# Kernel tuning notes

Hardware: AMD Instinct MI355X
Metric: run time of the kernel (lower is better)

## Reference

```python
"""Hybrid streaming-encoder trunk: DEPTH post-norm (DeepNorm) residual layers, each with
(1) a parallel-head-group token mixer (GLA chunked gated linear attention group + short
gated depthwise-conv group) sharing one combined input projection and one output
projection, and (2) a PEER product-key single-neuron expert channel mixer. Both sub-layers
are modulated per sequence by a conditioning vector c through adaLN shift/scale/gate.
All token mixing is chunk-causal with CHUNK = 64.

Inputs:  x (BATCH, SEQ, D_MODEL) float32, c (BATCH, D_MODEL) float32, per-layer weights
         stacked on a leading DEPTH axis.
Output:  (BATCH, SEQ, D_MODEL).
"""
import jax, jax.numpy as jnp
from jax import lax
import numpy as np

D_MODEL = 2048
BATCH = 8
SEQ = 2048
DEPTH = 4

CHUNK = 64
MIX_WIDTH = D_MODEL
GLA_WIDTH = D_MODEL // 2
GLA_HEADS = 4
GLA_KEY_WIDTH = GLA_WIDTH // 2
GLA_DK = GLA_KEY_WIDTH // GLA_HEADS
GLA_DV = GLA_WIDTH // GLA_HEADS
GLA_GATE_RANK = 16
GLA_GATE_TAU = 16.0
CONV_WIDTH = MIX_WIDTH - GLA_WIDTH
CONV_K = 3
IN_PROJ_WIDTH = 2 * GLA_KEY_WIDTH + 2 * GLA_WIDTH + GLA_GATE_RANK + 3 * CONV_WIDTH
PEER_HEADS = 8
N_KEYS = 128
N_EXPERTS = N_KEYS * N_KEYS
PEER_TOPK = 16
PEER_QDIM = 256
PEER_HALF = PEER_QDIM // 2
PEER_TOKEN_BLOCK = 128
DEEPNORM_ALPHA = (2.0 * DEPTH) ** 0.25
DEEPNORM_BETA = (8.0 * DEPTH) ** -0.25
EPS = 1e-5


def layer_norm(x, g, b):
    xf = x.astype(jnp.float32)
    mu = jnp.mean(xf, axis=-1, keepdims=True)
    var = jnp.mean(jnp.square(xf - mu), axis=-1, keepdims=True)
    y = (xf - mu) * lax.rsqrt(var + EPS) * g.astype(jnp.float32) + b.astype(jnp.float32)
    return y.astype(x.dtype)


def rms_norm(x, g):
    xf = x.astype(jnp.float32)
    y = xf * lax.rsqrt(jnp.mean(jnp.square(xf), axis=-1, keepdims=True) + EPS) * g.astype(jnp.float32)
    return y.astype(x.dtype)


def gla_chunk_state(q, k, v, a_lr, w_gate2, b_gate):
    """Gated linear attention with low-rank data-dependent decay.
    State S (H, DK, DV): S <- diag(alpha_t) S + k_t v_t^T. Frames of chunk c read the state
    at the end of chunk c (own chunk + all earlier frames): o_i = q_i^T S_c.
    q, k: (B,S,GLA_KEY_WIDTH); v: (B,S,GLA_WIDTH); a_lr: (B,S,RANK). Returns (B,S,H,DV) f32."""
    bsz, seq, _ = q.shape
    nc = seq // CHUNK
    f32 = jnp.float32
    qf = q.astype(f32).reshape(bsz, nc, CHUNK, GLA_HEADS, GLA_DK) * (GLA_DK ** -0.5)
    kf = k.astype(f32).reshape(bsz, nc, CHUNK, GLA_HEADS, GLA_DK)
    vf = v.astype(f32).reshape(bsz, nc, CHUNK, GLA_HEADS, GLA_DV)
    gate_logit = jnp.einsum('bsr,rk->bsk', a_lr.astype(f32), w_gate2.astype(f32)) + b_gate.astype(f32)
    log_a = (jax.nn.log_sigmoid(gate_logit) / GLA_GATE_TAU).reshape(bsz, nc, CHUNK, GLA_HEADS, GLA_DK)
    cum = jnp.cumsum(log_a, axis=2)
    total = cum[:, :, -1]
    k_dec = kf * jnp.exp(total[:, :, None] - cum)

    def step(state, xs):
        dec, kc, vc, qc = xs
        state = jnp.exp(dec)[..., None] * state + jnp.einsum('blhk,blhv->bhkv', kc, vc)
        return state, jnp.einsum('blhk,bhkv->blhv', qc, state)

    xs = (jnp.moveaxis(total, 1, 0), jnp.moveaxis(k_dec, 1, 0),
          jnp.moveaxis(vf, 1, 0), jnp.moveaxis(qf, 1, 0))
    init = jnp.zeros((bsz, GLA_HEADS, GLA_DK, GLA_DV), f32)
    _, o = lax.scan(step, init, xs)
    return jnp.moveaxis(o, 0, 1).reshape(bsz, seq, GLA_HEADS, GLA_DV)


def token_mixer(h, w_in, w_gate2, b_gate, gla_norm_g, conv_w, conv_norm_g, w_out):
    """Parallel head groups: GLA group (4 heads, 1024 wide) + short gated conv group
    (1024 depthwise channels). One combined input projection, one output projection."""
    bsz, seq, _ = h.shape
    proj = jnp.einsum('bsd,de->bse', h, w_in)
    widths = [GLA_KEY_WIDTH, GLA_KEY_WIDTH, GLA_WIDTH, GLA_WIDTH, GLA_GATE_RANK,
              CONV_WIDTH, CONV_WIDTH, CONV_WIDTH]
    split_at = np.cumsum(widths)[:-1].tolist()
    q, k, v, r, a_lr, cb, cc, ch = jnp.split(proj, split_at, axis=-1)

    o = gla_chunk_state(q, k, v, a_lr, w_gate2, b_gate).astype(h.dtype)
    o = rms_norm(o, gla_norm_g) * jax.nn.silu(r.reshape(bsz, seq, GLA_HEADS, GLA_DV))
    y_gla = o.reshape(bsz, seq, GLA_WIDTH)

    u = cc * ch
    up = jnp.pad(u, ((0, 0), (CONV_K - 1, 0), (0, 0)))
    conv = conv_w[0] * up[:, :-2] + conv_w[1] * up[:, 1:-1] + conv_w[2] * up[:, 2:]
    y_conv = rms_norm(cb * conv, conv_norm_g)

    y = jnp.concatenate([y_gla, y_conv], axis=-1)
    return jnp.einsum('bse,ed->bsd', y, w_out)


def peer_ffn(h, wq, keys, u_tab, v_tab):
    """PEER: 8 retrieval heads, product keys (2 x N_KEYS sub-keys per head), top-16 per
    half -> 256 candidates -> top-16, softmax gates; expert e adds g_e * v_e * gelu(u_e . x)."""
    bsz, seq, dm = h.shape
    t = bsz * seq
    xt = h.reshape(t, dm)
    q = jnp.einsum('td,de->te', xt, wq).reshape(t, PEER_HEADS, 2, PEER_HALF)
    s = jnp.einsum('thpd,hpnd->thpn', q, keys).astype(jnp.float32)
    sv, si = lax.top_k(s, PEER_TOPK)
    cand = sv[:, :, 0, :, None] + sv[:, :, 1, None, :]
    cv, ci = lax.top_k(cand.reshape(t, PEER_HEADS, PEER_TOPK * PEER_TOPK), PEER_TOPK)
    e1 = jnp.take_along_axis(si[:, :, 0], ci // PEER_TOPK, axis=-1)
    e2 = jnp.take_along_axis(si[:, :, 1], ci % PEER_TOPK, axis=-1)
    experts = e1 * N_KEYS + e2
    gates = jax.nn.softmax(cv, axis=-1).astype(h.dtype)

    nb = t // PEER_TOKEN_BLOCK

    def block(args):
        xb, eb, gb = args
        a = jnp.einsum('thkd,td->thk', u_tab[eb], xb)
        return jnp.einsum('thk,thkd->td', gb * jax.nn.gelu(a), v_tab[eb])

    y = lax.map(block, (xt.reshape(nb, PEER_TOKEN_BLOCK, dm),
                        experts.reshape(nb, PEER_TOKEN_BLOCK, PEER_HEADS, PEER_TOPK),
                        gates.reshape(nb, PEER_TOKEN_BLOCK, PEER_HEADS, PEER_TOPK)))
    return y.reshape(bsz, seq, dm)


def setup_inputs(seed: int = 0) -> dict:
    key = jax.random.key(seed)
    ks = jax.random.split(key, 20)
    nrm = lambda k, shape, s: jax.random.normal(k, shape, jnp.float32) * s
    L, D = DEPTH, D_MODEL
    return {
        "x": nrm(ks[0], (BATCH, SEQ, D), 1.0),
        "c": nrm(ks[1], (BATCH, D), 1.0),
        "ada_w": nrm(ks[2], (L, D, 6 * D), 0.2 * D ** -0.5),
        "ada_b": nrm(ks[3], (L, 6 * D), 0.01),
        "w_in": nrm(ks[4], (L, D, IN_PROJ_WIDTH), D ** -0.5),
        "w_gate2": nrm(ks[5], (L, GLA_GATE_RANK, GLA_KEY_WIDTH), GLA_GATE_RANK ** -0.5),
        "b_gate": nrm(ks[6], (L, GLA_KEY_WIDTH), 0.1),
        "gla_norm_g": 1.0 + nrm(ks[7], (L, GLA_DV), 0.02),
        "conv_w": nrm(ks[8], (L, CONV_K, CONV_WIDTH), CONV_K ** -0.5),
        "conv_norm_g": 1.0 + nrm(ks[9], (L, CONV_WIDTH), 0.02),
        "w_out": nrm(ks[10], (L, MIX_WIDTH, D), DEEPNORM_BETA * MIX_WIDTH ** -0.5),
        "ln1_g": 1.0 + nrm(ks[11], (L, D), 0.02),
        "ln1_b": nrm(ks[12], (L, D), 0.02),
        "peer_wq": nrm(ks[13], (L, D, PEER_HEADS * PEER_QDIM), D ** -0.5),
        "peer_keys": nrm(ks[14], (L, PEER_HEADS, 2, N_KEYS, PEER_HALF), PEER_HALF ** -0.5),
        "peer_u": nrm(ks[15], (L, N_EXPERTS, D), D ** -0.5),
        "peer_v": nrm(ks[16], (L, N_EXPERTS, D), DEEPNORM_BETA * PEER_HEADS ** -0.5),
        "ln2_g": 1.0 + nrm(ks[17], (L, D), 0.02),
        "ln2_b": nrm(ks[18], (L, D), 0.02),
    }


def reference(x, c, ada_w, ada_b, w_in, w_gate2, b_gate, gla_norm_g, conv_w, conv_norm_g,
              w_out, ln1_g, ln1_b, peer_wq, peer_keys, peer_u, peer_v, ln2_g, ln2_b):
    c_act = jax.nn.silu(c)
    for l in range(DEPTH):
        mod = jnp.einsum('bd,de->be', c_act, ada_w[l]) + ada_b[l]
        sh1, sc1, g1, sh2, sc2, g2 = jnp.split(mod[:, None, :], 6, axis=-1)
        h = x * (1.0 + sc1) + sh1
        mix = token_mixer(h, w_in[l], w_gate2[l], b_gate[l], gla_norm_g[l], conv_w[l],
                          conv_norm_g[l], w_out[l])
        x = layer_norm(DEEPNORM_ALPHA * x + (1.0 + g1) * mix, ln1_g[l], ln1_b[l])
        h = x * (1.0 + sc2) + sh2
        ffn = peer_ffn(h, peer_wq[l], peer_keys[l], peer_u[l], peer_v[l])
        x = layer_norm(DEEPNORM_ALPHA * x + (1.0 + g2) * ffn, ln2_g[l], ln2_b[l])
    return x
```

## Files before the change

kernel.hip:

```cpp
#include <hip/hip_runtime.h>
#include <cstdio>
#include <cstdint>
namespace pg8 {
#define PG8_LAS __attribute__((address_space(3)))
typedef unsigned short bf16_t;
typedef short bf16x8 __attribute__((ext_vector_type(8)));
typedef float f32x4 __attribute__((ext_vector_type(4)));
typedef unsigned u32x4 __attribute__((ext_vector_type(4)));
constexpr int BM = 256, BK = 64, HALF = 128, HTB = HALF * BK * 2  , STAGE_BYTES = 8 * HTB, NXCD = 8, WGM = 8;

__host__ __device__ __forceinline__ int lds_byte(int r, int c) { const int st = (r >> 4) * 2 + (c >> 5), rr = r & 15, cc = c & 31, ob = rr * 64 + cc * 2; return st * 1024 + (ob ^ (((ob >> 9) & 1) << 5)); }
__host__ __device__ __forceinline__ void stage_rc(int b, int& R, int& C) { const int st = b / 1024, sb = b % 1024, swz = sb ^ (((sb >> 9) & 1) << 5); R = (st >> 1) * 16 + swz / 64; C = (st & 1) * 32 + (swz % 64) / 2; }
__host__ __device__ __forceinline__ int perm32(int rho) { const int n = rho >> 4, i = rho & 15; return 8 * (i >> 2) + 4 * n + (i & 3); }

struct Unit { int pm, pn; };
struct Gemm { const bf16_t* A; const bf16_t* Bt; int M, N, K; };

struct StaticOrder {
    int nM, nN, nwg, G, c;
    __host__ __device__ void init(int M, int N, int G_, int c_) { nM = M / BM; nN = N / BM; nwg = nM * nN; G = G_; c = c_; }
    __host__ __device__ bool next(int i, Unit& u) const {
        const long L = (long)i * G + c; if (L >= nwg) return false;
        int wgid = (int)L; { const int q = nwg / NXCD, r = nwg % NXCD, xcd = wgid % NXCD, off = wgid / NXCD; wgid = (xcd < r ? xcd * (q + 1) : r * (q + 1) + (xcd - r) * q) + off; }
        const int nig = WGM * nN, gid = wgid / nig, fm = gid * WGM, gsz = (nM - fm) < WGM ? (nM - fm) : WGM;
// ... 514 lines not shown
#pragma unroll
        for (int i = 0; i < 16; ++i) u2[i] = cc[i] * chh[i];
        { const bf16* pr = proj + (size_t)(tfirst - 1) * NP; unpack16(*(const v4u*)(pr + PCC + c0), *(const v4u*)(pr + PCC + c0 + 8), cc); unpack16(*(const v4u*)(pr + PCH + c0), *(const v4u*)(pr + PCH + c0 + 8), chh); }
#pragma unroll
        for (int i = 0; i < 16; ++i) u1[i] = cc[i] * chh[i];
    }
    for (int it = 0; it < 8; ++it) { const int t = tfirst + it; const bf16* pr = proj + (size_t)t * NP;
        float o[16], r[16], cb[16], cc[16], chh[16];
#pragma unroll
        for (int j = 0; j < 4; ++j) { const f32x4 v = *(const f32x4*)(ogla + (size_t)t * 1024 + c0 + 4 * j); o[4 * j] = v.x; o[4 * j + 1] = v.y; o[4 * j + 2] = v.z; o[4 * j + 3] = v.w; }
        unpack16(*(const v4u*)(pr + PR + c0), *(const v4u*)(pr + PR + c0 + 8), r);
        unpack16(*(const v4u*)(pr + PCB + c0), *(const v4u*)(pr + PCB + c0 + 8), cb);
        unpack16(*(const v4u*)(pr + PCC + c0), *(const v4u*)(pr + PCC + c0 + 8), cc);
        unpack16(*(const v4u*)(pr + PCH + c0), *(const v4u*)(pr + PCH + c0 + 8), chh);
        float ss = 0.f;
#pragma unroll
        for (int i = 0; i < 16; ++i) ss += o[i] * o[i];
        ss += __shfl_xor(ss, 1); ss += __shfl_xor(ss, 2); ss += __shfl_xor(ss, 4); ss += __shfl_xor(ss, 8);
        const float rg = rsqrtf(ss * (1.0f / 256.f) + EPS);
        float val[16]; float s2 = 0.f;
#pragma unroll
        for (int i = 0; i < 16; ++i) { const float u0 = cc[i] * chh[i]; val[i] = cb[i] * (cw0[i] * u2[i] + cw1[i] * u1[i] + cw2[i] * u0); s2 += val[i] * val[i]; u2[i] = u1[i]; u1[i] = u0; }
        const float rc = rsqrtf(wave_sum(s2) * (1.0f / 1024.f) + EPS);
        v4u y0, y1, y2, y3;
#pragma unroll
        for (int j = 0; j < 4; ++j) {
            y0[j] = pk2(o[2 * j] * rg * gn[2 * j] * silu_f(r[2 * j]), o[2 * j + 1] * rg * gn[2 * j + 1] * silu_f(r[2 * j + 1]));
            y1[j] = pk2(o[8 + 2 * j] * rg * gn[8 + 2 * j] * silu_f(r[8 + 2 * j]), o[9 + 2 * j] * rg * gn[9 + 2 * j] * silu_f(r[9 + 2 * j]));
            y2[j] = pk2(val[2 * j] * rc * cn[2 * j], val[2 * j + 1] * rc * cn[2 * j + 1]);
            y3[j] = pk2(val[8 + 2 * j] * rc * cn[8 + 2 * j], val[9 + 2 * j] * rc * cn[9 + 2 * j]); }
        bf16* yr = ybuf + (size_t)t * D;
        *(v4u*)(yr + c0) = y0; *(v4u*)(yr + c0 + 8) = y1; *(v4u*)(yr + 1024 + c0) = y2; *(v4u*)(yr + 1024 + c0 + 8) = y3;
    }
}

__device__ __forceinline__ void ln1_chunk(const Args& a, int l, int lane, int wave, int ch) {
    const float* zbuf = (const float*)(a.ws + WS_Z); const float* mod = (const float*)(a.ws + WS_MOD);
    const int b = ch / NCH; const float* mb = mod + ((size_t)l * NB + b) * 6 * D;
    for (int it = 0; it < 8; ++it) { const int t = ch * 64 + wave * 8 + it;
        float z[32];
#pragma unroll
        for (int c = 0; c < 8; ++c) { const f32x4 v0 = *(const f32x4*)(zbuf + (size_t)t * D + (c * 64 + lane) * 4); z[c * 4] = v0.x; z[c * 4 + 1] = v0.y; z[c * 4 + 2] = v0.z; z[c * 4 + 3] = v0.w; }
        ln_tail(z, t, lane, a.in[11] + (size_t)l * D, a.in[12] + (size_t)l * D, (float*)(a.ws + WS_X1), mb + 3 * D, mb + 4 * D, (bf16*)(a.ws + WS_H2), a.ws + WS_HQ8, (float*)(a.ws + WS_HSC));
    }
}

template <int N> __device__ __forceinline__ void bitonic_sort_desc(float (&v)[N]) {
#pragma unroll
    for (int k = 2; k <= N; k <<= 1)
#pragma unroll
        for (int j = k >> 1; j > 0; j >>= 1)
#pragma unroll
            for (int i = 0; i < N; ++i) { const int p = i ^ j; if (p > i) { const bool desc = ((i & k) == 0); const float x = v[i], y = v[p]; const float mx = fmaxf(x, y), mn = fminf(x, y); v[i] = desc ? mx : mn; v[p] = desc ? mn : mx; } }
}
__device__ __forceinline__ void merge_top16(float (&x)[16], const float (&y)[16]) {
#pragma unroll
    for (int i = 0; i < 16; ++i) x[i] = fmaxf(x[i], y[15 - i]);
#pragma unroll
    for (int j = 8; j > 0; j >>= 1)
#pragma unroll
        for (int i = 0; i < 16; ++i) { const int p = i ^ j; if (p > i) { const float u = x[i], w = x[p]; x[i] = fmaxf(u, w); x[p] = fminf(u, w); } }
}
__device__ __forceinline__ void ce_desc(float& ka, int& pa, float& kb, int& pb) { const bool sw = kb > ka; const float k0 = sw ? kb : ka, k1 = sw ? ka : kb; const int p0 = sw ? pb : pa, p1 = sw ? pa : pb; ka = k0; pa = p0; kb = k1; pb = p1; }
__device__ __forceinline__ void bitonic_sort_desc_kp(float (&k)[16], int (&p)[16]) {
#pragma unroll
    for (int kk = 2; kk <= 16; kk <<= 1)
#pragma unroll
        for (int j = kk >> 1; j > 0; j >>= 1)
#pragma unroll
            for (int i = 0; i < 16; ++i) { const int q = i ^ j; if (q > i) { if ((i & kk) == 0) ce_desc(k[i], p[i], k[q], p[q]); else ce_desc(k[q], p[q], k[i], p[i]); } }
}
__device__ __forceinline__ void merge_top16_kp(float (&k)[16], int (&p)[16], const float (&k2)[16], const int (&p2)[16]) {
#pragma unroll
    for (int i = 0; i < 16; ++i) { const bool sw = k2[15 - i] > k[i]; k[i] = sw ? k2[15 - i] : k[i]; p[i] = sw ? p2[15 - i] : p[i]; }
#pragma unroll
    for (int j = 8; j > 0; j >>= 1)
#pragma unroll
        for (int i = 0; i < 16; ++i) { const int q = i ^ j; if (q > i) ce_desc(k[i], p[i], k[q], p[q]); }
}
__device__ constexpr int cand_i(int s) { return s < 16 ? 0 : s < 24 ? 1 : s < 29 ? 2 : s < 33 ? 3 : s < 36 ? 4 : s < 38 ? 5 : s < 40 ? 6 : s < 42 ? 7 : s < 50 ? s - 34 : -1; }
__device__ constexpr int cand_j(int s) { return s < 16 ? s : s < 24 ? s - 16 : s < 29 ? s - 24 : s < 33 ? s - 29 : s < 36 ? s - 33 : s < 38 ? s - 36 : s < 40 ? s - 38 : s < 42 ? s - 40 : s < 50 ? 0 : -1; }

__device__ __forceinline__ void peer_retrieve(const Args& a, int l, LAS unsigned char* lds, int lane, int wave, int ch) {
    const bf16* qbuf = (const bf16*)(a.ws + WS_Q); const bf16* keys = (const bf16*)(a.ws + WS_KEYS) + ((size_t)(l * 8 + wave) * 2) * 128 * 128;
    LAS int* eg_e = (LAS int*)lds; LAS float* eg_g = (LAS float*)(lds + 32768);
    const int l31 = lane & 31, l5 = lane >> 5, h = wave, t0 = ch * 64;
    for (int tt = 0; tt < 2; ++tt) {
        float sv[2][16];
#pragma unroll
        for (int p = 0; p < 2; ++p) {
            f32x16 acc[4];
#pragma unroll
            for (int nt = 0; nt < 4; ++nt)
#pragma unroll
                for (int r = 0; r < 16; ++r) acc[nt][r] = 0.f;
            const bf16* qp = qbuf + (size_t)(t0 + 32 * tt + l31) * D + h * 256 + p * 128 + 8 * l5;
            const bf16* kp = keys + (size_t)(p * 128 + l31) * 128 + 8 * l5;
#pragma unroll 2
            for (int ks = 0; ks < 8; ++ks) { const bf16x8 bq = *(const bf16x8*)(qp + 16 * ks);
#pragma unroll
                for (int nt = 0; nt < 4; ++nt) { const bf16x8 ak = *(const bf16x8*)(kp + (size_t)(32 * nt) * 128 + 16 * ks); acc[nt] = __builtin_amdgcn_mfma_f32_32x32x16_bf16(ak, bq, acc[nt], 0, 0, 0); } }
            float v[4][16];
#pragma unroll
            for (int nt = 0; nt < 4; ++nt)
#pragma unroll
                for (int r = 0; r < 16; ++r) { const unsigned idx = 32u * nt + (r & 3) + 8u * (r >> 2) + 4u * l5; v[nt][r] = __uint_as_float((__float_as_uint(acc[nt][r]) & 0xffffff80u) | idx); }
#pragma unroll
            for (int nt = 0; nt < 4; ++nt) bitonic_sort_desc<16>(v[nt]);
            merge_top16(v[0], v[1]); merge_top16(v[2], v[3]); merge_top16(v[0], v[2]);
            float o[16];
#pragma unroll
            for (int i = 0; i < 16; ++i) o[i] = __shfl_xor(v[0][i], 32);
            merge_top16(v[0], o);
#pragma unroll
            for (int i = 0; i < 16; ++i) sv[p][i] = v[0][i];
        }
        LAS unsigned char* idxb = (LAS unsigned char*)(lds + 69632) + wave * 2048 + lane * 32;
        { v4u w0, w1;
#pragma unroll
          for (int q4 = 0; q4 < 4; ++q4) {
              w0[q4] = (__float_as_uint(sv[0][4 * q4]) & 127u) | ((__float_as_uint(sv[0][4 * q4 + 1]) & 127u) << 8) | ((__float_as_uint(sv[0][4 * q4 + 2]) & 127u) << 16) | ((__float_as_uint(sv[0][4 * q4 + 3]) & 127u) << 24);
              w1[q4] = (__float_as_uint(sv[1][4 * q4]) & 127u) | ((__float_as_uint(sv[1][4 * q4 + 1]) & 127u) << 8) | ((__float_as_uint(sv[1][4 * q4 + 2]) & 127u) << 16) | ((__float_as_uint(sv[1][4 * q4 + 3]) & 127u) << 24); }
          *(LAS v4u*)(idxb) = w0; *(LAS v4u*)(idxb + 16) = w1; }
        float ck[4][16];
#pragma unroll
        for (int s = 0; s < 64; ++s) {
            if (cand_i(s) >= 0) { const unsigned b0 = __float_as_uint(sv[0][cand_i(s) < 0 ? 0 : cand_i(s)]), b1 = __float_as_uint(sv[1][cand_j(s) < 0 ? 0 : cand_j(s)]);
                const float sum = __uint_as_float(b0 & 0xffffff80u) + __uint_as_float(b1 & 0xffffff80u);
                ck[s >> 4][s & 15] = __uint_as_float((__float_as_uint(sum) & 0xffffff00u) | (unsigned)((cand_i(s) < 0 ? 0 : cand_i(s)) * 16 + (cand_j(s) < 0 ? 0 : cand_j(s)))); }
            else ck[s >> 4][s & 15] = -3.0e38f; }
        bitonic_sort_desc<16>(ck[1]); bitonic_sort_desc<16>(ck[2]);
        merge_top16(ck[0], ck[1]); merge_top16(ck[2], ck[3]); merge_top16(ck[0], ck[2]);
        LDS_WAIT(); asm volatile("" ::: "memory");
        float ex[16]; int ce[16]; float den = 0.f;
        const float cmax = __uint_as_float(__float_as_uint(ck[0][0]) & 0xffffff00u);
#pragma unroll
        for (int i = 0; i < 16; ++i) { const unsigned bits = __float_as_uint(ck[0][i]); ex[i] = __expf(__uint_as_float(bits & 0xffffff00u) - cmax); den += ex[i];
            ce[i] = (int)idxb[(bits >> 4) & 15u] * 128 + (int)idxb[16 + (bits & 15u)]; }
        const float inv = 1.0f / den;
        if (l5 == 0) {
            const int base = (32 * tt + l31) * 128 + h * 16;
#pragma unroll
            for (int i4 = 0; i4 < 4; ++i4) { *(LAS v4u*)(eg_e + base + 4 * i4) = (v4u){(unsigned)ce[4 * i4], (unsigned)ce[4 * i4 + 1], (unsigned)ce[4 * i4 + 2], (unsigned)ce[4 * i4 + 3]};
                *(LAS f32x4*)(eg_g + base + 4 * i4) = (f32x4){ex[4 * i4] * inv, ex[4 * i4 + 1] * inv, ex[4 * i4 + 2] * inv, ex[4 * i4 + 3] * inv}; }
        }
        LDS_WAIT(); asm volatile("" ::: "memory");
    }
}

typedef unsigned char uc4 __attribute__((ext_vector_type(4)));
constexpr int NSLICE = 16, SLICE_SHIFT = 10;
__device__ __forceinline__ int sdot4i(unsigned w, unsigned x, int acc) { return __builtin_amdgcn_sdot4((int)w, (int)x, acc, false); }
__device__ __forceinline__ void fma_ub4(unsigned w, float s, float& y0, float& y1, float& y2, float& y3) { const uc4 b = __builtin_bit_cast(uc4, w); y0 += s * (float)b.x; y1 += s * (float)b.y; y2 += s * (float)b.z; y3 += s * (float)b.w; }
__device__ __forceinline__ float peer_v_rows(float (&y)[32], const unsigned char* vt, const LAS int* se, const LAS float* sw, int base, int n, int lane) {
    float wsum = 0.f;
    for (int k0 = 0; k0 < n; k0 += 8) {
        v4u rw[8][2];
#pragma unroll
        for (int k = 0; k < 8; ++k) if (k0 + k < n) { const int e = __builtin_amdgcn_readfirstlane(se[base + k0 + k]); const unsigned char* row = vt + (size_t)e * D;
            rw[k][0] = *(const v4u*)(row + lane * 16); rw[k][1] = *(const v4u*)(row + (64 + lane) * 16); }
#pragma unroll
        for (int k = 0; k < 8; ++k) if (k0 + k < n) { const float wk = sw[base + k0 + k]; wsum += wk;
#pragma unroll
            for (int c = 0; c < 2; ++c)
#pragma unroll
                for (int d = 0; d < 4; ++d) fma_ub4(rw[k][c][d], wk, y[(c * 4 + d) * 4], y[(c * 4 + d) * 4 + 1], y[(c * 4 + d) * 4 + 2], y[(c * 4 + d) * 4 + 3]); }
    }
    return wsum;
}
__device__ __forceinline__ void peer_tail(const Args& a, int l, int t, int lane, float (&y)[32], float wsum, const float* mb, const float* mbn, bool last) {
    const float* x1buf = (const float*)(a.ws + WS_X1);
    const float woff = 128.0f * wsum;
    float z[32];
#pragma unroll
    for (int c = 0; c < 8; ++c) { const int col = (c * 64 + lane) * 4;
        const f32x4 x0 = *(const f32x4*)(x1buf + (size_t)t * D + col), g0 = *(const f32x4*)(mb + 5 * D + col);
        z[c * 4] = ALPHA * x0.x + (1.f + g0.x) * (y[c * 4] - woff); z[c * 4 + 1] = ALPHA * x0.y + (1.f + g0.y) * (y[c * 4 + 1] - woff);
        z[c * 4 + 2] = ALPHA * x0.z + (1.f + g0.z) * (y[c * 4 + 2] - woff); z[c * 4 + 3] = ALPHA * x0.w + (1.f + g0.w) * (y[c * 4 + 3] - woff); }
    ln_tail(z, t, lane, a.in[17] + (size_t)l * D, a.in[18] + (size_t)l * D, last ? a.out : (float*)(a.ws + WS_X), mbn, mbn + D, last ? (bf16*)nullptr : (bf16*)(a.ws + WS_H), nullptr, nullptr);
}
__device__ __forceinline__ void peer_experts(const Args& a, int l, LAS unsigned char* lds, int lane, int wave, int ch) {
    const float* mod = (const float*)(a.ws + WS_MOD);
    const unsigned char* ut = a.ws + WS_UT + (size_t)l * NE * D; const unsigned char* vt = a.ws + WS_VT + (size_t)l * NE * D; const unsigned char* hq8 = a.ws + WS_HQ8;
    const float* su = (const float*)(a.ws + WS_SU) + (size_t)l * NE; const float* sv = (const float*)(a.ws + WS_SV) + (size_t)l * NE; const float* hsc = (const float*)(a.ws + WS_HSC);
    const LAS int* eg_e = (const LAS int*)lds; const LAS float* eg_g = (const LAS float*)(lds + 32768);
    LAS int* se = (LAS int*)(lds + 65536); LAS float* sw = (LAS float*)(lds + 98304); LAS int* soff = (LAS int*)(lds + LDSCTL_OFF + 256);
    const int b = ch / NCH; const bool last = (l == NL - 1);
    const float* mb = mod + ((size_t)l * NB + b) * 6 * D; const float* mbn = mod + ((size_t)(last ? l : l + 1) * NB + b) * 6 * D;
    const int b5 = (lane >> 5) & 1, b4 = (lane >> 4) & 1, b3 = (lane >> 3) & 1;
    for (int it = 0; it < 8; ++it) {
        const int tl = wave * 8 + it;
        const int e0 = eg_e[tl * 128 + lane], e1 = eg_e[tl * 128 + 64 + lane]; const float g0 = eg_g[tl * 128 + lane], g1 = eg_g[tl * 128 + 64 + lane];
        const int s0 = e0 >> SLICE_SHIFT, s1 = e1 >> SLICE_SHIFT;
        int run = 0, pos0 = 0, pos1 = 0;
#pragma unroll
        for (int s = 0; s < NSLICE; ++s) {
            const unsigned long long m0 = __ballot(s0 == s), m1 = __ballot(s1 == s);
            const int c0 = __popcll(m0), c1 = __popcll(m1);
            const int r0 = __builtin_amdgcn_mbcnt_hi((unsigned)(m0 >> 32), __builtin_amdgcn_mbcnt_lo((unsigned)m0, 0u)), r1 = __builtin_amdgcn_mbcnt_hi((unsigned)(m1 >> 32), __builtin_amdgcn_mbcnt_lo((unsigned)m1, 0u));
            if (s0 == s) pos0 = run + r0;
            if (s1 == s) pos1 = run + c0 + r1;
            if (lane == 0) soff[tl * 17 + s] = run;
            run += c0 + c1;
        }
        if (lane == 0) soff[tl * 17 + 16] = run;
        se[tl * 128 + pos0] = e0; sw[tl * 128 + pos0] = g0; se[tl * 128 + pos1] = e1; sw[tl * 128 + pos1] = g1;
    }
    LDS_WAIT(); asm volatile("" ::: "memory");
    for (int s = 0; s < NSLICE; ++s) {
        for (int it = 0; it < 8; ++it) {
            const int tl = wave * 8 + it, t = ch * 64 + tl;
            const int base = __builtin_amdgcn_readfirstlane(soff[tl * 17 + s]), n = __builtin_amdgcn_readfirstlane(soff[tl * 17 + s + 1]) - base;
            if (n <= 0) continue;
            const v4u hq0 = *(const v4u*)(hq8 + (size_t)t * D + lane * 16), hq1 = *(const v4u*)(hq8 + (size_t)t * D + (64 + lane) * 16);
            const float shs = hsc[t];
            for (int k0 = 0; k0 < n; k0 += 8) {
                v4u rw[8][2];
#pragma unroll
                for (int k = 0; k < 8; ++k) { if (k0 + k < n) { const int e = __builtin_amdgcn_readfirstlane(se[tl * 128 + base + k0 + k]); const unsigned char* row = ut + (size_t)e * D;
                        rw[k][0] = *(const v4u*)(row + lane * 16); rw[k][1] = *(const v4u*)(row + (64 + lane) * 16); }
                    else { rw[k][0] = (v4u){0u, 0u, 0u, 0u}; rw[k][1] = (v4u){0u, 0u, 0u, 0u}; } }
                float p[8];
#pragma unroll
                for (int k = 0; k < 8; ++k) { int acc = 0;
#pragma unroll
                    for (int d = 0; d < 4; ++d) { acc = sdot4i(rw[k][0][d], hq0[d], acc); acc = sdot4i(rw[k][1][d], hq1[d], acc); }
                    p[k] = (float)acc; }
                float q4[4], r2[2];
#pragma unroll
                for (int k = 0; k < 4; ++k) { const float send = b5 ? p[k] : p[k + 4], keep = b5 ? p[k + 4] : p[k]; q4[k] = keep + __shfl_xor(send, 32); }
#pragma unroll
                for (int k = 0; k < 2; ++k) { const float send = b4 ? q4[k] : q4[k + 2], keep = b4 ? q4[k + 2] : q4[k]; r2[k] = keep + __shfl_xor(send, 16); }
                float s1; { const float send = b3 ? r2[0] : r2[1], keep = b3 ? r2[1] : r2[0]; s1 = keep + __shfl_xor(send, 8); }
                s1 += __shfl_xor(s1, 4); s1 += __shfl_xor(s1, 2); s1 += __shfl_xor(s1, 1);
                const int slot = k0 + (lane >> 3); const bool valid = slot < n; const int idx = tl * 128 + base + (valid ? slot : 0);
                const int er = se[idx]; const float gt = sw[idx];
                const float wgt = gt * gelu_tanh_f(s1 * su[er] * shs) * sv[er];
                LDS_WAIT(); asm volatile("" ::: "memory");
                if (valid && (lane & 7) == 0) sw[idx] = wgt;
            }
        }
    }
    LDS_WAIT(); asm volatile("" ::: "memory");
    for (int sub = 0; sub < 4; ++sub) {
        const int tlA = wave * 8 + 2 * sub, tlB = tlA + 1;
        float yA[32], yB[32]; float wsA = 0.f, wsB = 0.f;
#pragma unroll
        for (int i = 0; i < 32; ++i) { yA[i] = 0.f; yB[i] = 0.f; }
        for (int s = 0; s < NSLICE; ++s) {
            { const int base = __builtin_amdgcn_readfirstlane(soff[tlA * 17 + s]), n = __builtin_amdgcn_readfirstlane(soff[tlA * 17 + s + 1]) - base;
              wsA += peer_v_rows(yA, vt, se + tlA * 128, sw + tlA * 128, base, n, lane); }
            { const int base = __builtin_amdgcn_readfirstlane(soff[tlB * 17 + s]), n = __builtin_amdgcn_readfirstlane(soff[tlB * 17 + s + 1]) - base;
              wsB += peer_v_rows(yB, vt, se + tlB * 128, sw + tlB * 128, base, n, lane); }
        }
        peer_tail(a, l, ch * 64 + tlA, lane, yA, wsA, mb, mbn, last);
        peer_tail(a, l, ch * 64 + tlB, lane, yB, wsB, mb, mbn, last);
    }
}

#ifndef MK_PER_PHASE
#define MK_PER_PHASE 0
#endif
__global__ void __launch_bounds__(NTHREADS, 2) mk_fwd(Args a) {
    extern __shared__ __attribute__((aligned(16))) unsigned char lds_raw[];
    LAS unsigned char* lds = (LAS unsigned char*)lds_raw;
    const int tid = threadIdx.x, lane = tid & 63, wave = __builtin_amdgcn_readfirstlane(tid >> 6), G = gridDim.x, bx = blockIdx.x;
    if (tid < 64) ((LAS unsigned*)(lds + LDSCTL_OFF))[tid] = 0u;
    __syncthreads();
    unsigned* ctl = (unsigned*)(a.ws + WS_CTL);
    XcdBarrier bar; bar.bar = ctl + CW_BAR; bar.x = 0; bar.st = nullptr;
    const bool use_bar = (a.ph_hi - a.ph_lo) > 1;
    if (use_bar) bar = xcd_barrier_post(ctl + CW_BAR, (volatile LAS unsigned*)(lds + LDSCTL_OFF));
    const int lo = a.ph_lo, hi = a.ph_hi;
#ifndef PH_MASK
#define PH_MASK 0x1ff
#endif
#define IN(k) (lo <= (k) && (k) < hi)
#define EN(b) ((PH_MASK >> (b)) & 1)
#ifndef REP_MASK
#define REP_MASK 0
#endif
#ifndef REP_EXTRA
#define REP_EXTRA 2
#endif
#define REPS(b) (1 + ((REP_MASK >> (b)) & 1) * REP_EXTRA)
#define REP_BEGIN(b) for (int rep_ = 0; rep_ < REPS(b); ++rep_) {
#define REP_END(b) if (rep_ + 1 < REPS(b)) xcd_barrier(bar); }
#define SEAM(k) do { if (IN((k) + 1)) xcd_barrier(bar); } while (0)
#define PHASE_IDS() int tidp = tid; asm volatile("" : "+v"(tidp)); const int lanep = tidp & 63, wavep = __builtin_amdgcn_readfirstlane(tidp >> 6); (void)lanep; (void)wavep
    if (EN(0) && IN(0)) { REP_BEGIN(0) PHASE_IDS(); ph_prologue_a(a, lds, tidp, lanep, wavep, bx, G); REP_END(0) SEAM(0); }
    if (EN(1) && IN(1)) { REP_BEGIN(1) PHASE_IDS(); ph_prologue_b(a, lds, tidp, lanep, wavep, bx, G); REP_END(1) SEAM(1); }
    for (int l = 0; l < NL; ++l) {
        const int pb = 2 + 7 * l;
        const float* mod = (const float*)(a.ws + WS_MOD);
        if (EN(2) && IN(pb + 0)) {
            REP_BEGIN(2) PHASE_IDS();
            pg8::Gemm g{(const pg8::bf16_t*)(a.ws + WS_H), (const pg8::bf16_t*)(a.ws + WS_WIN) + (size_t)l * INW * D, T, NP, D}; pg8::StaticOrder S; S.init(T, NP, G, bx);
            pg8::EpiBf16P E{(pg8::bf16_t*)(a.ws + WS_PROJ), NP};
            pg8::gemm_phase<pg8::EpiBf16P, pg8::StaticOrder, true, true>(lds + RING_OFF, g, S, E, tidp);
            for (int ch = bx; ch < NCHUNK; ch += G) gate_prep(a, l, lds, tidp, lanep, wavep, ch);
            REP_END(2) SEAM(pb + 0);
        }
        if (EN(3) && IN(pb + 1)) { REP_BEGIN(3) PHASE_IDS(); for (int un = bx; un < 256; un += G) gla_unit(a, lds, tidp, lanep, wavep, un); REP_END(3) SEAM(pb + 1); }
        if (EN(4) && IN(pb + 2)) { REP_BEGIN(4) PHASE_IDS(); for (int ch = bx; ch < NCHUNK; ch += G) mixpost_chunk(a, l, lanep, wavep, ch); REP_END(4) SEAM(pb + 2); }
        if (EN(5) && IN(pb + 3)) {
            REP_BEGIN(5) PHASE_IDS();
            pg8::Gemm g{(const pg8::bf16_t*)(a.ws + WS_Y), (const pg8::bf16_t*)(a.ws + WS_WOUT) + (size_t)l * D * D, T, D, D}; pg8::StaticOrder S; S.init(T, D, G, bx);
            pg8::EpiResid E{(float*)(a.ws + WS_Z), l == 0 ? a.in[0] : (const float*)(a.ws + WS_X), mod + (size_t)l * NB * 6 * D + 2 * D, ALPHA};
            pg8::gemm_phase<pg8::EpiResid, pg8::StaticOrder, true, true>(lds + RING_OFF, g, S, E, tidp);
            REP_END(5) SEAM(pb + 3);
        }
        if (EN(6) && IN(pb + 4)) { REP_BEGIN(6) PHASE_IDS(); for (int ch = bx; ch < NCHUNK; ch += G) ln1_chunk(a, l, lanep, wavep, ch); REP_END(6) SEAM(pb + 4); }
        if (EN(7) && IN(pb + 5)) {
            REP_BEGIN(7) PHASE_IDS();
            pg8::Gemm g{(const pg8::bf16_t*)(a.ws + WS_H2), (const pg8::bf16_t*)(a.ws + WS_WQ) + (size_t)l * D * D, T, D, D}; pg8::StaticOrder S; S.init(T, D, G, bx);
            pg8::EpiBf16P E{(pg8::bf16_t*)(a.ws + WS_Q), D};
            pg8::gemm_phase<pg8::EpiBf16P, pg8::StaticOrder, true, true>(lds + RING_OFF, g, S, E, tidp);
            REP_END(7) SEAM(pb + 5);
        }
#ifndef PEER_DBG
#define PEER_DBG 0
#endif
#ifndef L2PROBE
#define L2PROBE 0
#endif
        if (EN(8) && IN(pb + 6)) {
            REP_BEGIN(8)
            for (int ch = bx; ch < NCHUNK; ch += G) { { PHASE_IDS(); peer_retrieve(a, l, lds, lanep, wavep, ch); } __syncthreads(); { PHASE_IDS(); peer_experts(a, l, lds, lanep, wavep, ch); } __syncthreads(); }
            REP_END(8) SEAM(pb + 6);
        }
    }
#undef IN
#undef SEAM
}

extern "C" void kernel_launch(void* const* d_in, const int* in_sizes, int n_in, void* d_out, int out_size, void* d_ws, size_t ws_size, hipStream_t stream) {
    static int grid = 0;
    if (grid == 0) {
        if (n_in != 19 || in_sizes[0] != T * D || out_size != T * D || ws_size < WS_END) { fprintf(stderr, "kernel_launch: unexpected shapes / workspace (%d inputs, ws %zu); nothing launched\n", n_in, ws_size); grid = -1; return; }
        int dev = 0, cus = 0, per_cu = 0;
        if (hipGetDevice(&dev) != hipSuccess || hipDeviceGetAttribute(&cus, hipDeviceAttributeMultiprocessorCount, dev) != hipSuccess) { grid = -1; return; }
        if (hipFuncSetAttribute((const void*)mk_fwd, hipFuncAttributeMaxDynamicSharedMemorySize, LDS_BYTES) != hipSuccess) { fprintf(stderr, "kernel_launch: hipFuncSetAttribute failed\n"); grid = -1; return; }
        if (hipOccupancyMaxActiveBlocksPerMultiprocessor(&per_cu, (const void*)mk_fwd, NTHREADS, LDS_BYTES) != hipSuccess || per_cu < 1) fprintf(stderr, "kernel_launch: occupancy query reports %d\n", per_cu);
        (void)hipGetLastError();
        grid = cus;
    }
    if (grid < 0) return;
    if (hipMemsetAsync((char*)d_ws + WS_CTL, 0, CTL_ZERO_BYTES, stream) != hipSuccess) return;
    Args a{};
    for (int i = 0; i < 19; ++i) a.in[i] = (const float*)d_in[i];
    a.out = (float*)d_out; a.ws = (unsigned char*)d_ws;
#if MK_PER_PHASE
    for (int p = 0; p < NPHASES; ++p) { a.ph_lo = p; a.ph_hi = p + 1; hipLaunchKernelGGL(mk_fwd, dim3(grid), dim3(NTHREADS), LDS_BYTES, stream, a); }
#else
    a.ph_lo = 0; a.ph_hi = NPHASES;
    hipLaunchKernelGGL(mk_fwd, dim3(grid), dim3(NTHREADS), LDS_BYTES, stream, a);
#endif
}
```

Measured before the change: 8.202 ms.

## Flatten PEER expert loops into double-buffered software-pipelined gathers across tokens

Restructures the PEER expert phase so that each wave first builds a flat list of (token, slot) entries with a wave-level exclusive scan. It then runs a fixed-length loop over that list in which gathers of the next group of expert U/V rows are issued while the current group is being computed (double buffering). Tokens' quantized hidden rows are staged in LDS, and expert indices are narrowed to 16-bit to save LDS space. This is meant to remove the per-slice/per-token short loops with wait-bound gathers and improve memory-latency hiding, at the cost of more registers and LDS, an extra syncthreads, and a fixed 64-iteration loop that assumes exactly 128 or 512 entries per wave.

```diff
diff --git a/kernel.hip b/kernel.hip
--- a/kernel.hip
+++ b/kernel.hip
@@ -690,22 +690,6 @@
 constexpr int NSLICE = 16, SLICE_SHIFT = 10;
 __device__ __forceinline__ int sdot4i(unsigned w, unsigned x, int acc) { return __builtin_amdgcn_sdot4((int)w, (int)x, acc, false); }
 __device__ __forceinline__ void fma_ub4(unsigned w, float s, float& y0, float& y1, float& y2, float& y3) { const uc4 b = __builtin_bit_cast(uc4, w); y0 += s * (float)b.x; y1 += s * (float)b.y; y2 += s * (float)b.z; y3 += s * (float)b.w; }
-__device__ __forceinline__ float peer_v_rows(float (&y)[32], const unsigned char* vt, const LAS int* se, const LAS float* sw, int base, int n, int lane) {
-    float wsum = 0.f;
-    for (int k0 = 0; k0 < n; k0 += 8) {
-        v4u rw[8][2];
-#pragma unroll
-        for (int k = 0; k < 8; ++k) if (k0 + k < n) { const int e = __builtin_amdgcn_readfirstlane(se[base + k0 + k]); const unsigned char* row = vt + (size_t)e * D;
-            rw[k][0] = *(const v4u*)(row + lane * 16); rw[k][1] = *(const v4u*)(row + (64 + lane) * 16); }
-#pragma unroll
-        for (int k = 0; k < 8; ++k) if (k0 + k < n) { const float wk = sw[base + k0 + k]; wsum += wk;
-#pragma unroll
-            for (int c = 0; c < 2; ++c)
-#pragma unroll
-                for (int d = 0; d < 4; ++d) fma_ub4(rw[k][c][d], wk, y[(c * 4 + d) * 4], y[(c * 4 + d) * 4 + 1], y[(c * 4 + d) * 4 + 2], y[(c * 4 + d) * 4 + 3]); }
-    }
-    return wsum;
-}
 __device__ __forceinline__ void peer_tail(const Args& a, int l, int t, int lane, float (&y)[32], float wsum, const float* mb, const float* mbn, bool last) {
     const float* x1buf = (const float*)(a.ws + WS_X1);
     const float woff = 128.0f * wsum;
@@ -717,15 +701,24 @@
         z[c * 4 + 2] = ALPHA * x0.z + (1.f + g0.z) * (y[c * 4 + 2] - woff); z[c * 4 + 3] = ALPHA * x0.w + (1.f + g0.w) * (y[c * 4 + 3] - woff); }
     ln_tail(z, t, lane, a.in[17] + (size_t)l * D, a.in[18] + (size_t)l * D, last ? a.out : (float*)(a.ws + WS_X), mbn, mbn + D, last ? (bf16*)nullptr : (bf16*)(a.ws + WS_H), nullptr, nullptr);
 }
-__device__ __forceinline__ void peer_experts(const Args& a, int l, LAS unsigned char* lds, int lane, int wave, int ch) {
+__device__ __forceinline__ int wave_excl_scan(int v, int lane, int& total) {
+    int x = v;
+#pragma unroll
+    for (int o = 1; o < 64; o <<= 1) { const int y = __shfl_up(x, o); if (lane >= o) x += y; }
+    total = __shfl(x, 63);
+    return x - v;
+}
+__device__ __forceinline__ void peer_experts(const Args& a, int l, LAS unsigned char* lds, int lane0, int wave, int ch) {
+    const int lane = lane0;
     const float* mod = (const float*)(a.ws + WS_MOD);
     const unsigned char* ut = a.ws + WS_UT + (size_t)l * NE * D; const unsigned char* vt = a.ws + WS_VT + (size_t)l * NE * D; const unsigned char* hq8 = a.ws + WS_HQ8;
     const float* su = (const float*)(a.ws + WS_SU) + (size_t)l * NE; const float* sv = (const float*)(a.ws + WS_SV) + (size_t)l * NE; const float* hsc = (const float*)(a.ws + WS_HSC);
     const LAS int* eg_e = (const LAS int*)lds; const LAS float* eg_g = (const LAS float*)(lds + 32768);
-    LAS int* se = (LAS int*)(lds + 65536); LAS float* sw = (LAS float*)(lds + 98304); LAS int* soff = (LAS int*)(lds + LDSCTL_OFF + 256);
+    LAS unsigned short* se = (LAS unsigned short*)(lds + 65536); LAS float* sw = (LAS float*)(lds + 81920); LAS int* soff = (LAS int*)(lds + LDSCTL_OFF + 256);
+    LAS unsigned short* flat = (LAS unsigned short*)(lds + LDSCTL_OFF + 4608) + wave * 512;
+    LAS unsigned char* hql = lds + wave * 8192;
     const int b = ch / NCH; const bool last = (l == NL - 1);
     const float* mb = mod + ((size_t)l * NB + b) * 6 * D; const float* mbn = mod + ((size_t)(last ? l : l + 1) * NB + b) * 6 * D;
-    const int b5 = (lane >> 5) & 1, b4 = (lane >> 4) & 1, b3 = (lane >> 3) & 1;
     for (int it = 0; it < 8; ++it) {
         const int tl = wave * 8 + it;
         const int e0 = eg_e[tl * 128 + lane], e1 = eg_e[tl * 128 + 64 + lane]; const float g0 = eg_g[tl * 128 + lane], g1 = eg_g[tl * 128 + 64 + lane];
@@ -742,57 +735,84 @@
             run += c0 + c1;
         }
         if (lane == 0) soff[tl * 17 + 16] = run;
-        se[tl * 128 + pos0] = e0; sw[tl * 128 + pos0] = g0; se[tl * 128 + pos1] = e1; sw[tl * 128 + pos1] = g1;
-    }
-    LDS_WAIT(); asm volatile("" ::: "memory");
-    for (int s = 0; s < NSLICE; ++s) {
-        for (int it = 0; it < 8; ++it) {
-            const int tl = wave * 8 + it, t = ch * 64 + tl;
-            const int base = __builtin_amdgcn_readfirstlane(soff[tl * 17 + s]), n = __builtin_amdgcn_readfirstlane(soff[tl * 17 + s + 1]) - base;
-            if (n <= 0) continue;
-            const v4u hq0 = *(const v4u*)(hq8 + (size_t)t * D + lane * 16), hq1 = *(const v4u*)(hq8 + (size_t)t * D + (64 + lane) * 16);
-            const float shs = hsc[t];
-            for (int k0 = 0; k0 < n; k0 += 8) {
-                v4u rw[8][2];
-#pragma unroll
-                for (int k = 0; k < 8; ++k) { if (k0 + k < n) { const int e = __builtin_amdgcn_readfirstlane(se[tl * 128 + base + k0 + k]); const unsigned char* row = ut + (size_t)e * D;
-                        rw[k][0] = *(const v4u*)(row + lane * 16); rw[k][1] = *(const v4u*)(row + (64 + lane) * 16); }
-                    else { rw[k][0] = (v4u){0u, 0u, 0u, 0u}; rw[k][1] = (v4u){0u, 0u, 0u, 0u}; } }
-                float p[8];
-#pragma unroll
-                for (int k = 0; k < 8; ++k) { int acc = 0;
-#pragma unroll
-                    for (int d = 0; d < 4; ++d) { acc = sdot4i(rw[k][0][d], hq0[d], acc); acc = sdot4i(rw[k][1][d], hq1[d], acc); }
-                    p[k] = (float)acc; }
-                float q4[4], r2[2];
-#pragma unroll
-                for (int k = 0; k < 4; ++k) { const float send = b5 ? p[k] : p[k + 4], keep = b5 ? p[k + 4] : p[k]; q4[k] = keep + __shfl_xor(send, 32); }
-#pragma unroll
-                for (int k = 0; k < 2; ++k) { const float send = b4 ? q4[k] : q4[k + 2], keep = b4 ? q4[k + 2] : q4[k]; r2[k] = keep + __shfl_xor(send, 16); }
-                float s1; { const float send = b3 ? r2[0] : r2[1], keep = b3 ? r2[1] : r2[0]; s1 = keep + __shfl_xor(send, 8); }
-                s1 += __shfl_xor(s1, 4); s1 += __shfl_xor(s1, 2); s1 += __shfl_xor(s1, 1);
-                const int slot = k0 + (lane >> 3); const bool valid = slot < n; const int idx = tl * 128 + base + (valid ? slot : 0);
-                const int er = se[idx]; const float gt = sw[idx];
-                const float wgt = gt * gelu_tanh_f(s1 * su[er] * shs) * sv[er];
-                LDS_WAIT(); asm volatile("" ::: "memory");
-                if (valid && (lane & 7) == 0) sw[idx] = wgt;
-            }
-        }
-    }
-    LDS_WAIT(); asm volatile("" ::: "memory");
+        se[tl * 128 + pos0] = (unsigned short)e0; sw[tl * 128 + pos0] = g0; se[tl * 128 + pos1] = (unsigned short)e1; sw[tl * 128 + pos1] = g1;
+    }
+    __syncthreads();
+    for (int half = 0; half < 2; ++half) {
+        int laneL = lane0; asm volatile("" : "+v"(laneL)); const int lane = laneL;
+        const int b5 = (lane >> 5) & 1, b4 = (lane >> 4) & 1, b3 = (lane >> 3) & 1;
+        const int tl0 = wave * 8 + 4 * half;
+        { const int itA = lane & 3, sA = lane >> 2, tlq = (tl0 + itA) * 17;
+          const int baseA = soff[tlq + sA], nA = soff[tlq + sA + 1] - baseA; int tot;
+          const int exA = wave_excl_scan(nA, lane, tot);
+          for (int j = 0; j < nA; ++j) flat[exA + j] = (unsigned short)((itA << 7) | (baseA + j)); }
+        float shsr[4];
+#pragma unroll
+        for (int it = 0; it < 4; ++it) { const int t = ch * 64 + tl0 + it; *(LAS v4u*)(hql + it * 2048 + lane * 16) = *(const v4u*)(hq8 + (size_t)t * D + lane * 16);
+            *(LAS v4u*)(hql + it * 2048 + (64 + lane) * 16) = *(const v4u*)(hq8 + (size_t)t * D + (64 + lane) * 16); shsr[it] = hsc[t]; }
+        LDS_WAIT(); asm volatile("" ::: "memory");
+        v4u bufA[8][2], bufB[8][2];
+#define PU_LOAD(buf, j_) do { _Pragma("unroll") for (int k_ = 0; k_ < 8; ++k_) { const int d_ = __builtin_amdgcn_readfirstlane((int)flat[(j_) * 8 + k_]); \
+            const int e_ = __builtin_amdgcn_readfirstlane((int)se[(tl0 + (d_ >> 7)) * 128 + (d_ & 127)]); const unsigned char* row_ = ut + (size_t)e_ * D; \
+            buf[k_][0] = *(const v4u*)(row_ + lane * 16); buf[k_][1] = *(const v4u*)(row_ + (64 + lane) * 16); } } while (0)
+#define PU_COMP(buf, j_) do { float p_[8]; \
+            _Pragma("unroll") for (int k_ = 0; k_ < 8; ++k_) { const int d_ = __builtin_amdgcn_readfirstlane((int)flat[(j_) * 8 + k_]); \
+                const v4u h0_ = *(const LAS v4u*)(hql + (d_ >> 7) * 2048 + lane * 16), h1_ = *(const LAS v4u*)(hql + (d_ >> 7) * 2048 + (64 + lane) * 16); int acc_ = 0; \
+                _Pragma("unroll") for (int q_ = 0; q_ < 4; ++q_) { acc_ = sdot4i(buf[k_][0][q_], h0_[q_], acc_); acc_ = sdot4i(buf[k_][1][q_], h1_[q_], acc_); } p_[k_] = (float)acc_; } \
+            float q4_[4], r2_[2]; \
+            _Pragma("unroll") for (int k_ = 0; k_ < 4; ++k_) { const float send_ = b5 ? p_[k_] : p_[k_ + 4], keep_ = b5 ? p_[k_ + 4] : p_[k_]; q4_[k_] = keep_ + __shfl_xor(send_, 32); } \
+            _Pragma("unroll") for (int k_ = 0; k_ < 2; ++k_) { const float send_ = b4 ? q4_[k_] : q4_[k_ + 2], keep_ = b4 ? q4_[k_ + 2] : q4_[k_]; r2_[k_] = keep_ + __shfl_xor(send_, 16); } \
+            float s1_; { const float send_ = b3 ? r2_[0] : r2_[1], keep_ = b3 ? r2_[1] : r2_[0]; s1_ = keep_ + __shfl_xor(send_, 8); } \
+            s1_ += __shfl_xor(s1_, 4); s1_ += __shfl_xor(s1_, 2); s1_ += __shfl_xor(s1_, 1); \
+            const int dd_ = (int)flat[(j_) * 8 + (lane >> 3)]; const int itd_ = dd_ >> 7, idx_ = (tl0 + itd_) * 128 + (dd_ & 127); \
+            const int er_ = (int)se[idx_]; const float gt_ = sw[idx_]; \
+            const float shs_ = itd_ == 0 ? shsr[0] : (itd_ == 1 ? shsr[1] : (itd_ == 2 ? shsr[2] : shsr[3])); \
+            const float wgt_ = gt_ * gelu_tanh_f(s1_ * su[er_] * shs_) * sv[er_]; \
+            LDS_WAIT(); asm volatile("" ::: "memory"); \
+            if ((lane & 7) == 0) sw[idx_] = wgt_; } while (0)
+        PU_LOAD(bufA, 0);
+        for (int j = 0; j < 64; j += 2) {
+            PU_LOAD(bufB, j + 1);
+            PU_COMP(bufA, j);
+            if (j + 2 < 64) PU_LOAD(bufA, j + 2);
+            PU_COMP(bufB, j + 1);
+        }
+#undef PU_LOAD
+#undef PU_COMP
+        LDS_WAIT(); asm volatile("" ::: "memory");
+    }
     for (int sub = 0; sub < 4; ++sub) {
-        const int tlA = wave * 8 + 2 * sub, tlB = tlA + 1;
+        int laneL = lane0; asm volatile("" : "+v"(laneL)); const int lane = laneL;
+        const int tl0 = wave * 8 + 2 * sub;
+        { int nA = 0, baseA = 0; const int ab = lane & 1, sA = (lane >> 1) & 15, tlq = (tl0 + ab) * 17; int tot;
+          if (lane < 32) { baseA = soff[tlq + sA]; nA = soff[tlq + sA + 1] - baseA; }
+          const int exA = wave_excl_scan(nA, lane, tot);
+          for (int j = 0; j < nA; ++j) flat[exA + j] = (unsigned short)((ab << 7) | (baseA + j)); }
+        LDS_WAIT(); asm volatile("" ::: "memory");
         float yA[32], yB[32]; float wsA = 0.f, wsB = 0.f;
 #pragma unroll
         for (int i = 0; i < 32; ++i) { yA[i] = 0.f; yB[i] = 0.f; }
-        for (int s = 0; s < NSLICE; ++s) {
-            { const int base = __builtin_amdgcn_readfirstlane(soff[tlA * 17 + s]), n = __builtin_amdgcn_readfirstlane(soff[tlA * 17 + s + 1]) - base;
-              wsA += peer_v_rows(yA, vt, se + tlA * 128, sw + tlA * 128, base, n, lane); }
-            { const int base = __builtin_amdgcn_readfirstlane(soff[tlB * 17 + s]), n = __builtin_amdgcn_readfirstlane(soff[tlB * 17 + s + 1]) - base;
-              wsB += peer_v_rows(yB, vt, se + tlB * 128, sw + tlB * 128, base, n, lane); }
-        }
-        peer_tail(a, l, ch * 64 + tlA, lane, yA, wsA, mb, mbn, last);
-        peer_tail(a, l, ch * 64 + tlB, lane, yB, wsB, mb, mbn, last);
+        v4u bufA[4][2], bufB[4][2];
+#define PV_LOAD(buf, j_) do { _Pragma("unroll") for (int k_ = 0; k_ < 4; ++k_) { const int d_ = __builtin_amdgcn_readfirstlane((int)flat[(j_) * 4 + k_]); \
+            const int e_ = __builtin_amdgcn_readfirstlane((int)se[(tl0 + (d_ >> 7)) * 128 + (d_ & 127)]); const unsigned char* row_ = vt + (size_t)e_ * D; \
+            buf[k_][0] = *(const v4u*)(row_ + lane * 16); buf[k_][1] = *(const v4u*)(row_ + (64 + lane) * 16); } } while (0)
+#define PV_ROW(buf, k_, y_, ws_, wk_) do { ws_ += wk_; _Pragma("unroll") for (int c_ = 0; c_ < 2; ++c_) _Pragma("unroll") for (int q_ = 0; q_ < 4; ++q_) \
+            fma_ub4(buf[k_][c_][q_], wk_, y_[(c_ * 4 + q_) * 4], y_[(c_ * 4 + q_) * 4 + 1], y_[(c_ * 4 + q_) * 4 + 2], y_[(c_ * 4 + q_) * 4 + 3]); } while (0)
+#define PV_COMP(buf, j_) do { _Pragma("unroll") for (int k_ = 0; k_ < 4; ++k_) { const int d_ = __builtin_amdgcn_readfirstlane((int)flat[(j_) * 4 + k_]); \
+            const float wk_ = sw[(tl0 + (d_ >> 7)) * 128 + (d_ & 127)]; \
+            if ((d_ >> 7) == 0) PV_ROW(buf, k_, yA, wsA, wk_); else PV_ROW(buf, k_, yB, wsB, wk_); } } while (0)
+        PV_LOAD(bufA, 0);
+        for (int j = 0; j < 64; j += 2) {
+            PV_LOAD(bufB, j + 1);
+            PV_COMP(bufA, j);
+            if (j + 2 < 64) PV_LOAD(bufA, j + 2);
+            PV_COMP(bufB, j + 1);
+        }
+#undef PV_LOAD
+#undef PV_ROW
+#undef PV_COMP
+        { int laneT = lane0; asm volatile("" : "+v"(laneT)); peer_tail(a, l, ch * 64 + tl0, laneT, yA, wsA, mb, mbn, last); }
+        { int laneT = lane0; asm volatile("" : "+v"(laneT)); peer_tail(a, l, ch * 64 + tl0 + 1, laneT, yB, wsB, mb, mbn, last); }
     }
 }
 
```

Result: faster. 7.968 ms (-2.9%).
